# Kernel optimization log

Hardware: AMD Instinct MI355X
Metric: run time of the kernel (lower is better)

The kernel has to match this reference:

```python
"""One inference step (DEPTH layers) of a hybrid decoder with parallel head groups per layer.

Per layer:
  h = RMSNorm(x); z = h @ w_in (one combined projection, columns split among head groups)
  group A: sliding-window (128) grouped-query softmax attention with per-head learned sinks,
           per-head RMS QK-norm, no positional encoding, banded 128-query blocks
  group B: multi-scale retention (per-head decay gamma_h = 1 - 2^(-5-h)), rotary on q/k,
           chunkwise-recurrent form, per-head RMS norm, swish output gate
  x = x + concat(A, B) @ w_out
  x = x + relu(RMSNorm(x) @ w_up)^2 @ w_down

Inputs:
  x_prompt    (BATCH, SEQ, D_MODEL)          positions 0..SEQ-1
  x_sample    (DEC_BATCH, DEC_SEQ, D_MODEL)  positions PAST_LEN..PAST_LEN+DEC_SEQ-1
  cache_k_win (DEPTH, DEC_BATCH, W, ATT_KV_HEADS, ATT_HEAD_DIM)  last W=min(WINDOW,PAST_LEN) keys (post QK-norm)
  cache_v_win (DEPTH, DEC_BATCH, W, ATT_KV_HEADS, ATT_HEAD_DIM)  last W values
  state_ret   (DEPTH, DEC_BATCH, RET_HEADS, RET_DK, RET_DV)      retention state at position PAST_LEN-1
  weights (leading DEPTH axis).
Returns tuple:
  (y_prompt (BATCH, SEQ, D_MODEL),
   y_sample (DEC_BATCH, DEC_SEQ, D_MODEL),
   new_k_win_prompt (DEPTH, BATCH, W, ATT_KV_HEADS, ATT_HEAD_DIM),
   new_v_win_prompt (DEPTH, BATCH, W, ATT_KV_HEADS, ATT_HEAD_DIM),
   new_state_ret_prompt (DEPTH, BATCH, RET_HEADS, RET_DK, RET_DV),
   new_k_win_sample (DEPTH, DEC_BATCH, W, ATT_KV_HEADS, ATT_HEAD_DIM),
   new_v_win_sample (DEPTH, DEC_BATCH, W, ATT_KV_HEADS, ATT_HEAD_DIM),
   new_state_ret_sample (DEPTH, DEC_BATCH, RET_HEADS, RET_DK, RET_DV))
"""
import jax, jax.numpy as jnp
from jax import lax

D_MODEL = 2048
BATCH = 1
SEQ = 8192
DEPTH = 1
DEC_BATCH = 128
DEC_SEQ = 1
PAST_LEN = 8192

ATT_HEADS = 16
ATT_KV_HEADS = 2
ATT_HEAD_DIM = 64
ATT_GROUP = ATT_HEADS // ATT_KV_HEADS
WINDOW = 128
BLOCK = WINDOW
RET_HEADS = 4
RET_DK = 256
RET_DV = 256
RET_CHUNK = 128
ROPE_BASE = 10000.0
D_FF = 4 * D_MODEL
EPS = 1e-6

ATT_WIDTH = ATT_HEADS * ATT_HEAD_DIM
KV_WIDTH = ATT_KV_HEADS * ATT_HEAD_DIM
RET_QK_WIDTH = RET_HEADS * RET_DK
RET_V_WIDTH = RET_HEADS * RET_DV
MIX_WIDTH = ATT_WIDTH + RET_V_WIDTH
IN_WIDTH = ATT_WIDTH + 2 * KV_WIDTH + 2 * RET_QK_WIDTH + 2 * RET_V_WIDTH
IN_SPLITS = (ATT_WIDTH,
             ATT_WIDTH + KV_WIDTH,
             ATT_WIDTH + 2 * KV_WIDTH,
             ATT_WIDTH + 2 * KV_WIDTH + RET_QK_WIDTH,
             ATT_WIDTH + 2 * KV_WIDTH + 2 * RET_QK_WIDTH,
             ATT_WIDTH + 2 * KV_WIDTH + 2 * RET_QK_WIDTH + RET_V_WIDTH)


def _rmsnorm(x, g):
    xf = x.astype(jnp.float32)
    var = jnp.mean(jnp.square(xf), axis=-1, keepdims=True)
    return (xf * lax.rsqrt(var + EPS) * g.astype(jnp.float32)).astype(x.dtype)


def _rotary(x, pos):
    half = x.shape[-1] // 2
    inv = ROPE_BASE ** (-jnp.arange(half, dtype=jnp.float32) / half)
    ang = pos.astype(jnp.float32)[:, None] * inv[None, :]
    cos = jnp.cos(ang)[None, :, None, :]
    sin = jnp.sin(ang)[None, :, None, :]
    xf = x.astype(jnp.float32)
    x1, x2 = xf[..., :half], xf[..., half:]
    return jnp.concatenate([x1 * cos - x2 * sin, x2 * cos + x1 * sin], axis=-1).astype(x.dtype)


def _sink_softmax(s, mask, sinks):
    s = jnp.where(mask, s, -jnp.inf)
    sk = sinks.astype(jnp.float32).reshape(ATT_KV_HEADS, ATT_GROUP)[:, :, None, None]
    m = jnp.maximum(jnp.max(s, axis=-1, keepdims=True), sk)
    p = jnp.exp(s - m)
    return p / (jnp.sum(p, axis=-1, keepdims=True) + jnp.exp(sk - m))


def _swa_prompt(q, k, v, sinks):
    B, L = q.shape[:2]
    nb = L // BLOCK
    qb = q.reshape(B, nb, BLOCK, ATT_KV_HEADS, ATT_GROUP, ATT_HEAD_DIM)
    kb = k.reshape(B, nb, BLOCK, ATT_KV_HEADS, ATT_HEAD_DIM)
    vb = v.reshape(B, nb, BLOCK, ATT_KV_HEADS, ATT_HEAD_DIM)
    shift = ((0, 0), (1, 0), (0, 0), (0, 0), (0, 0))
    kk = jnp.concatenate([jnp.pad(kb[:, :-1], shift), kb], axis=2)
    vv = jnp.concatenate([jnp.pad(vb[:, :-1], shift), vb], axis=2)
    s = jnp.einsum('bnikgd,bnjkd->bnkgij', qb, kk,
                   preferred_element_type=jnp.float32) * (ATT_HEAD_DIM ** -0.5)
    blk = jnp.arange(nb)[:, None]
    qpos = blk * BLOCK + jnp.arange(BLOCK)[None, :]
    kpos = (blk - 1) * BLOCK + jnp.arange(2 * BLOCK)[None, :]
    rel = qpos[:, :, None] - kpos[:, None, :]
    mask = (rel >= 0) & (rel <= WINDOW) & (kpos[:, None, :] >= 0)
    p = _sink_softmax(s, mask[None, :, None, None], sinks)
    o = jnp.einsum('bnkgij,bnjkd->bnikgd', p.astype(v.dtype), vv)
    wb = min(WINDOW, L)
    return o.reshape(B, L, ATT_WIDTH), k[:, L - wb:], v[:, L - wb:]


def _swa_decode(q, k, v, k_buf, v_buf, sinks):
    B, T = q.shape[:2]
    W = k_buf.shape[1]
    kk = jnp.concatenate([k_buf, k], axis=1)
    vv = jnp.concatenate([v_buf, v], axis=1)
    qg = q.reshape(B, T, ATT_KV_HEADS, ATT_GROUP, ATT_HEAD_DIM)
    s = jnp.einsum('btkgd,bjkd->bkgtj', qg, kk,
                   preferred_element_type=jnp.float32) * (ATT_HEAD_DIM ** -0.5)
    qpos = PAST_LEN + jnp.arange(T)
    kpos = jnp.concatenate([PAST_LEN - W + jnp.arange(W), PAST_LEN + jnp.arange(T)])
    rel = qpos[:, None] - kpos[None, :]
    mask = (rel >= 0) & (rel <= WINDOW)
    p = _sink_softmax(s, mask[None, None, None], sinks)
    o = jnp.einsum('bkgtj,bjkd->btkgd', p.astype(v.dtype), vv)
    return o.reshape(B, T, ATT_WIDTH), kk[:, T:], vv[:, T:]


def _retention(q, k, v, s0):
    B, L = q.shape[:2]
    C = RET_CHUNK if L % RET_CHUNK == 0 else L
    n = L // C
    log_g = jnp.log1p(-jnp.exp2(-5.0 - jnp.arange(RET_HEADS, dtype=jnp.float32)))
    idx = jnp.arange(C, dtype=jnp.float32)
    rel = idx[:, None] - idx[None, :]
    dmask = jnp.where(rel[None] >= 0,
                      jnp.exp(log_g[:, None, None] * jnp.maximum(rel, 0.0)[None]), 0.0)
    qc = q.reshape(B, n, C, RET_HEADS, RET_DK)
    kc = k.reshape(B, n, C, RET_HEADS, RET_DK)
    vc = v.reshape(B, n, C, RET_HEADS, RET_DV)
    att = jnp.einsum('bnihd,bnjhd->bnhij', qc, kc) * dmask
    o_intra = jnp.einsum('bnhij,bnjhv->bnihv', att, vc)
    k_dec = kc * jnp.exp(log_g[None, :] * (C - 1.0 - idx)[:, None])[None, None, :, :, None]
    kv = jnp.einsum('bnjhd,bnjhv->bnhdv', k_dec, vc)
    chunk_decay = jnp.exp(log_g * C)[:, None, None]

    def step(s, kv_n):
        return chunk_decay * s + kv_n, s

    s_final, s_prev = lax.scan(step, s0, jnp.moveaxis(kv, 1, 0))
    s_prev = jnp.moveaxis(s_prev, 0, 1)
    q_dec = qc * jnp.exp(log_g[None, :] * (idx + 1.0)[:, None])[None, None, :, :, None]
    o_inter = jnp.einsum('bnihd,bnhdv->bnihv', q_dec, s_prev)
    return (o_intra + o_inter).reshape(B, L, RET_HEADS, RET_DV), s_final


def _layer(x, pos, k_buf, v_buf, s0, ln1_g, w_in, q_norm_g, k_norm_g, attn_sinks,
           ret_norm_g, w_out, ln2_g, w_up, w_down):
    B, L, _ = x.shape
    h = _rmsnorm(x, ln1_g)
    z = h @ w_in
    aq, ak, av, rq, rk, rv, rg = jnp.split(z, IN_SPLITS, axis=-1)
    aq = _rmsnorm(aq.reshape(B, L, ATT_HEADS, ATT_HEAD_DIM), q_norm_g)
    ak = _rmsnorm(ak.reshape(B, L, ATT_KV_HEADS, ATT_HEAD_DIM), k_norm_g)
    av = av.reshape(B, L, ATT_KV_HEADS, ATT_HEAD_DIM)
    if k_buf is None:
        a_out, k_new, v_new = _swa_prompt(aq, ak, av, attn_sinks)
    else:
        a_out, k_new, v_new = _swa_decode(aq, ak, av, k_buf, v_buf, attn_sinks)
    rq = _rotary(rq.reshape(B, L, RET_HEADS, RET_DK), pos)
    rk = _rotary(rk.reshape(B, L, RET_HEADS, RET_DK), pos)
    rv = rv.reshape(B, L, RET_HEADS, RET_DV)
    r_o, s_new = _retention(rq.astype(jnp.float32),
                            rk.astype(jnp.float32) * (RET_DK ** -0.5),
                            rv.astype(jnp.float32), s0.astype(jnp.float32))
    r_o = _rmsnorm(r_o, ret_norm_g.reshape(RET_HEADS, RET_DV)).reshape(B, L, RET_V_WIDTH)
    r_out = r_o.astype(x.dtype) * jax.nn.silu(rg)
    x = x + jnp.concatenate([a_out, r_out], axis=-1) @ w_out
    h2 = _rmsnorm(x, ln2_g)
    x = x + jnp.square(jax.nn.relu(h2 @ w_up)) @ w_down
    return x, k_new, v_new, s_new.astype(x.dtype)


def setup_inputs(seed: int = 0) -> dict:
    key = jax.random.key(seed)
    ks = jax.random.split(key, 16)
    wb = min(WINDOW, PAST_LEN)
    f32 = jnp.float32
    nrm = lambda k, shape, scale: jax.random.normal(k, shape, f32) * scale
    return {
        'x_prompt': nrm(ks[0], (BATCH, SEQ, D_MODEL), 1.0),
        'x_sample': nrm(ks[1], (DEC_BATCH, DEC_SEQ, D_MODEL), 1.0),
        'cache_k_win': nrm(ks[2], (DEPTH, DEC_BATCH, wb, ATT_KV_HEADS, ATT_HEAD_DIM), 1.0),
        'cache_v_win': nrm(ks[3], (DEPTH, DEC_BATCH, wb, ATT_KV_HEADS, ATT_HEAD_DIM), 1.0),
        'state_ret': nrm(ks[4], (DEPTH, DEC_BATCH, RET_HEADS, RET_DK, RET_DV), 0.3),
        'ln1_g': 1.0 + nrm(ks[5], (DEPTH, D_MODEL), 0.02),
        'w_in': nrm(ks[6], (DEPTH, D_MODEL, IN_WIDTH), D_MODEL ** -0.5),
        'q_norm_g': 1.0 + nrm(ks[7], (DEPTH, ATT_HEAD_DIM), 0.02),
        'k_norm_g': 1.0 + nrm(ks[8], (DEPTH, ATT_HEAD_DIM), 0.02),
        'attn_sinks': nrm(ks[9], (DEPTH, ATT_HEADS), 0.5),
        'ret_norm_g': 1.0 + nrm(ks[10], (DEPTH, RET_V_WIDTH), 0.02),
        'w_out': nrm(ks[11], (DEPTH, MIX_WIDTH, D_MODEL), MIX_WIDTH ** -0.5),
        'ln2_g': 1.0 + nrm(ks[12], (DEPTH, D_MODEL), 0.02),
        'w_up': nrm(ks[13], (DEPTH, D_MODEL, D_FF), D_MODEL ** -0.5),
        'w_down': nrm(ks[14], (DEPTH, D_FF, D_MODEL), D_FF ** -0.5),
    }


def reference(x_prompt, x_sample, cache_k_win, cache_v_win, state_ret, ln1_g, w_in, q_norm_g,
              k_norm_g, attn_sinks, ret_norm_g, w_out, ln2_g, w_up, w_down):
    pos_p = jnp.arange(x_prompt.shape[1], dtype=jnp.int32)
    pos_s = PAST_LEN + jnp.arange(x_sample.shape[1], dtype=jnp.int32)
    yp, ys = x_prompt, x_sample
    kp_l, vp_l, sp_l, ks_l, vs_l, ss_l = [], [], [], [], [], []
    s0_p = jnp.zeros((x_prompt.shape[0], RET_HEADS, RET_DK, RET_DV), jnp.float32)
    for l in range(DEPTH):
        w = (ln1_g[l], w_in[l], q_norm_g[l], k_norm_g[l], attn_sinks[l], ret_norm_g[l],
             w_out[l], ln2_g[l], w_up[l], w_down[l])
        yp, kp, vp, sp = _layer(yp, pos_p, None, None, s0_p, *w)
        ys, kn, vn, sn = _layer(ys, pos_s, cache_k_win[l], cache_v_win[l], state_ret[l], *w)
        kp_l.append(kp); vp_l.append(vp); sp_l.append(sp)
        ks_l.append(kn); vs_l.append(vn); ss_l.append(sn)
    return (yp, ys, jnp.stack(kp_l), jnp.stack(vp_l), jnp.stack(sp_l),
            jnp.stack(ks_l), jnp.stack(vs_l), jnp.stack(ss_l))
```

## Files before the change

kernel.hip:

```cpp
#include <hip/hip_runtime.h>
#include <hip/hip_cooperative_groups.h>
#include <cstdio>
#include <cstdint>
namespace cg = cooperative_groups;

#ifndef DUPMASK
#define DUPMASK 0
#endif
#define DI __device__ __forceinline__
#define LAS __attribute__((address_space(3)))
typedef float f32x2 __attribute__((ext_vector_type(2)));
typedef float f32x16 __attribute__((ext_vector_type(16)));
typedef short s16x4 __attribute__((ext_vector_type(4)));
typedef unsigned u32x2 __attribute__((ext_vector_type(2)));
typedef __bf16 bf16x2v __attribute__((ext_vector_type(2)));

constexpr int DM = 2048, LP = 8192, NS = 128, MR = LP + NS  , MP = 8448  ;
constexpr int INW = 5376, FF = 8192;
constexpr int C_AQ = 0, C_AK = 1024, C_AV = 1152, C_RQ = 1280, C_RK = 2304, C_RV = 3328, C_RG = 4352;
constexpr float EPS = 1e-6f;

DI unsigned pk2(float lo, float hi) { f32x2 v = {lo, hi}; return __builtin_bit_cast(unsigned, __builtin_convertvector(v, bf16x2v)); }
DI float bflo(unsigned u) { return __uint_as_float(u << 16); }
DI float bfhi(unsigned u) { return __uint_as_float(u & 0xffff0000u); }
// ... 147 lines not shown
        voffA[i] = (unsigned)(R * K + C) * 2u; voffB[i] = (unsigned)(Rb * K + C) * 2u; }
    const size_t kstep = (size_t)(BK * 2);
    const size_t hstep = (size_t)HALF * K * 2;
    const size_t tstep = 2 * hstep;
    const unsigned ldsw = (unsigned)wid * 1024u;
    const int aoff = lds_byte(wr * 64 + fr, fq * 8), boff = lds_byte(wc * 32 + fr, fq * 8);
#define PG8_SA(b, h) (((b) * 2 + (h)) * HTB)
#define PG8_SB(b, h) ((4 + (b) * 2 + (h)) * HTB)
#define PG8_STAGE(bufoff, gbase, voff) do { _Pragma("unroll") for (int _i = 0; _i < 2; ++_i) \
        __builtin_amdgcn_global_load_lds((const unsigned*)((const char*)(gbase) + (voff)[_i]), (PG8_LAS unsigned*)(lds + (bufoff) + ldsw + _i * 8192), 16, 0, 0); } while (0)
#define PG8_LDA(dst, b, h) do { _Pragma("unroll") for (int m = 0; m < 4; ++m) _Pragma("unroll") for (int k = 0; k < 2; ++k) dst[m][k] = *(const PG8_LAS bf16x8*)(lds + PG8_SA(b, h) + aoff + m * 2048 + k * 1024); } while (0)
#define PG8_LDB(dst, b, h) do { _Pragma("unroll") for (int n = 0; n < 2; ++n) _Pragma("unroll") for (int k = 0; k < 2; ++k) dst[n][k] = *(const PG8_LAS bf16x8*)(lds + PG8_SB(b, h) + boff + n * 2048 + k * 1024); } while (0)
#define PG8_MMA(ai, bj, At, Bt) do { __builtin_amdgcn_s_setprio(1); _Pragma("unroll") for (int m = 0; m < 4; ++m) _Pragma("unroll") for (int n = 0; n < 2; ++n) _Pragma("unroll") for (int k = 0; k < 2; ++k) \
        acc[ai][bj][m][n] = __builtin_amdgcn_mfma_f32_16x16x32_bf16(Bt[n][k], At[m][k], acc[ai][bj][m][n], 0, 0, 0); __builtin_amdgcn_s_setprio(0); } while (0)
#define PG8_WAIT_V(n) asm volatile("s_waitcnt vmcnt(" #n ")" ::: "memory")
#define PG8_WAIT_L(n) asm volatile("s_waitcnt lgkmcnt(" #n ")" ::: "memory")
#define PG8_BAR __builtin_amdgcn_s_barrier()
#define PG8_SCHED __builtin_amdgcn_sched_barrier(0)
    Unit cur, nxt; int ui = 0;
    if (!S.next(0, cur)) return;
    f32x4 acc[2][2][4][2];
#pragma unroll
    for (int a = 0; a < 2; ++a)
#pragma unroll
        for (int b = 0; b < 2; ++b)
#pragma unroll
            for (int m = 0; m < 4; ++m)
#pragma unroll
                for (int n = 0; n < 2; ++n) acc[a][b][m][n] = (f32x4){0.f, 0.f, 0.f, 0.f};
    bf16x8 At[4][2], B0[2][2], B1[2][2];
    const char* cA = (const char*)g.A + (size_t)cur.pm * tstep; const char* cB = (const char*)g.Bt + (size_t)cur.pn * tstep;
    S.a_ready(cur);
    if constexpr (SP2) {
        PG8_STAGE(PG8_SB(0, 0), cB, voffB); PG8_STAGE(PG8_SB(0, 1), cB + hstep, voffB); PG8_STAGE(PG8_SA(0, 0), cA, voffA); PG8_STAGE(PG8_SA(0, 1), cA + hstep, voffA);
        if (wr == 1) PG8_BAR;
        PG8_WAIT_V(2); PG8_BAR;
        PG8_STAGE(PG8_SB(1, 0), cB + kstep, voffB); PG8_STAGE(PG8_SA(1, 0), cA + kstep, voffA); PG8_STAGE(PG8_SB(1, 1), cB + hstep + kstep, voffB);
        PG8_WAIT_V(6); PG8_BAR;
    } else {
        PG8_STAGE(PG8_SB(0, 0), cB, voffB); PG8_STAGE(PG8_SA(0, 0), cA, voffA); PG8_STAGE(PG8_SB(0, 1), cB + hstep, voffB); PG8_STAGE(PG8_SA(0, 1), cA + hstep, voffA);
        if (wr == 1) PG8_BAR;
        PG8_WAIT_V(4); PG8_BAR;
        PG8_STAGE(PG8_SB(1, 0), cB + kstep, voffB); PG8_STAGE(PG8_SA(1, 0), cA + kstep, voffA); PG8_STAGE(PG8_SB(1, 1), cB + hstep + kstep, voffB);
        PG8_WAIT_V(6); PG8_BAR;
    }
    for (;;) {
        const bool has_next = S.next(ui + 1, nxt);
        const char* nA = has_next ? (const char*)g.A + (size_t)nxt.pm * tstep : cA; const char* nB = has_next ? (const char*)g.Bt + (size_t)nxt.pn * tstep : cB;
        for (int t = 0; t < nt; t += 2) {
            const bool last = (t == nt - 2);
            const char* a1 = cA + (size_t)(t + 1) * kstep;
            const char* a2 = last ? nA : cA + (size_t)(t + 2) * kstep; const char* b2 = last ? nB : cB + (size_t)(t + 2) * kstep;
            const char* a3 = a2 + kstep; const char* b3 = b2 + kstep;
            if (last && has_next) S.a_ready(nxt);
            if constexpr (SP2) {
            PG8_LDB(B0, 0, 0); PG8_LDB(B1, 0, 1); PG8_SCHED; PG8_LDA(At, 0, 0); PG8_STAGE(PG8_SA(1, 1), a1 + hstep, voffA);
            PG8_WAIT_V(8); PG8_WAIT_L(0); PG8_BAR; PG8_MMA(0, 0, At, B0); PG8_MMA(0, 1, At, B1); PG8_BAR; PG8_SCHED;
            PG8_LDA(At, 0, 1); PG8_STAGE(PG8_SB(0, 0), b2, voffB); PG8_STAGE(PG8_SB(0, 1), b2 + hstep, voffB); PG8_STAGE(PG8_SA(0, 0), a2, voffA);
            PG8_WAIT_V(8); PG8_WAIT_L(0); PG8_BAR; PG8_MMA(1, 0, At, B0); PG8_MMA(1, 1, At, B1); PG8_BAR; PG8_SCHED;
            PG8_LDB(B0, 1, 0); PG8_LDB(B1, 1, 1); PG8_SCHED; PG8_LDA(At, 1, 0); PG8_STAGE(PG8_SA(0, 1), a2 + hstep, voffA);
            PG8_WAIT_V(8); PG8_WAIT_L(0); PG8_BAR; PG8_MMA(0, 0, At, B0); PG8_MMA(0, 1, At, B1); PG8_BAR; PG8_SCHED;
            PG8_LDA(At, 1, 1); PG8_STAGE(PG8_SB(1, 0), b3, voffB); PG8_STAGE(PG8_SB(1, 1), b3 + hstep, voffB); PG8_STAGE(PG8_SA(1, 0), a3, voffA);
            PG8_WAIT_V(8); PG8_WAIT_L(0); PG8_BAR; PG8_MMA(1, 0, At, B0); PG8_MMA(1, 1, At, B1); PG8_BAR; PG8_SCHED;
            } else {
            PG8_LDB(B0, 0, 0); PG8_SCHED; PG8_LDA(At, 0, 0); PG8_STAGE(PG8_SA(1, 1), a1 + hstep, voffA);
            PG8_WAIT_L(8); PG8_BAR; PG8_WAIT_L(0); PG8_MMA(0, 0, At, B0); PG8_BAR; PG8_SCHED;
            PG8_LDB(B1, 0, 1); PG8_STAGE(PG8_SB(0, 0), b2, voffB);
            PG8_BAR; PG8_WAIT_L(0); PG8_MMA(0, 1, At, B1); PG8_BAR;
            PG8_LDA(At, 0, 1); PG8_STAGE(PG8_SA(0, 0), a2, voffA);
            PG8_BAR; PG8_WAIT_L(0); PG8_MMA(1, 0, At, B0); PG8_BAR; PG8_SCHED;
            PG8_STAGE(PG8_SB(0, 1), b2 + hstep, voffB);
            PG8_WAIT_V(6); PG8_BAR; PG8_MMA(1, 1, At, B1); PG8_BAR;
            PG8_LDB(B0, 1, 0); PG8_SCHED; PG8_LDA(At, 1, 0); PG8_STAGE(PG8_SA(0, 1), a2 + hstep, voffA);
            PG8_WAIT_L(8); PG8_BAR; PG8_WAIT_L(0); PG8_MMA(0, 0, At, B0); PG8_BAR; PG8_SCHED;
            PG8_LDB(B1, 1, 1); PG8_STAGE(PG8_SB(1, 0), b3, voffB);
            PG8_BAR; PG8_WAIT_L(0); PG8_MMA(0, 1, At, B1); PG8_BAR;
            PG8_LDA(At, 1, 1); PG8_STAGE(PG8_SA(1, 0), a3, voffA);
            PG8_BAR; PG8_WAIT_L(0); PG8_MMA(1, 0, At, B0); PG8_BAR; PG8_SCHED;
            PG8_STAGE(PG8_SB(1, 1), b3 + hstep, voffB);
            PG8_WAIT_V(6); PG8_BAR; PG8_MMA(1, 1, At, B1); PG8_BAR;
            }
        }
        if constexpr (ALIGN_EPI) { if (wr == 0) PG8_BAR; }
        if constexpr (!Epi::AFTER_DRAIN) { E(acc, cur, wr, wc, fr, fq); S.done(cur); }
        if (!has_next) break;
#pragma unroll
        for (int a = 0; a < 2; ++a)
#pragma unroll
            for (int b = 0; b < 2; ++b)
#pragma unroll
                for (int m = 0; m < 4; ++m)
#pragma unroll
                    for (int n = 0; n < 2; ++n) acc[a][b][m][n] = (f32x4){0.f, 0.f, 0.f, 0.f};
        cur = nxt; cA = nA; cB = nB; ++ui;
        if constexpr (ALIGN_EPI) { if (wr == 1) PG8_BAR; }
    }
    PG8_WAIT_V(0);
    if constexpr (!ALIGN_EPI) { if (wr == 0) PG8_BAR; }
    PG8_BAR;
    if constexpr (Epi::AFTER_DRAIN) { E.fused(acc, cur, wr, wc, fr, fq, lds, wid, lane); S.done(cur); }
#undef PG8_SA
#undef PG8_SB
#undef PG8_STAGE
#undef PG8_LDA
#undef PG8_LDB
#undef PG8_MMA
#undef PG8_WAIT_V
#undef PG8_WAIT_L
#undef PG8_BAR
#undef PG8_SCHED
}
}

using pg8::bf16_t; using pg8::bf16x8; using pg8::f32x4; using pg8::u32x4;
#define MFMA32(a, b, c) __builtin_amdgcn_mfma_f32_32x32x16_bf16((a), (b), (c), 0, 0, 0)
DI int crow(int reg, int h) { return (reg & 3) + 8 * (reg >> 2) + 4 * h; }
DI float wave_sum(float v) {
#pragma unroll
    for (int o = 1; o < 64; o <<= 1) v += __shfl_xor(v, o);
    return v;
}
DI float wave_max(float v) {
#pragma unroll
    for (int o = 1; o < 64; o <<= 1) v = fmaxf(v, __shfl_xor(v, o));
    return v;
}
DI bf16x8 pack8(const f32x16& x, int s) { u32x4 p; p.x = pk2(x[8 * s], x[8 * s + 1]); p.y = pk2(x[8 * s + 2], x[8 * s + 3]); p.z = pk2(x[8 * s + 4], x[8 * s + 5]); p.w = pk2(x[8 * s + 6], x[8 * s + 7]); return __builtin_bit_cast(bf16x8, p); }
DI bf16x8 cat4(s16x4 lo, s16x4 hi) { return __builtin_shufflevector(lo, hi, 0, 1, 2, 3, 4, 5, 6, 7); }
DI f32x16 zero16() { f32x16 z;
#pragma unroll
    for (int i = 0; i < 16; ++i) z[i] = 0.f;
    return z; }
DI float gamma_of(int h) { return 1.0f - exp2f(-5.0f - (float)h); }

constexpr size_t MiB = 1u << 20;
constexpr size_t WS_WIN = 1 * MiB;
constexpr size_t WS_WOUT = 23 * MiB;
constexpr size_t WS_WUP = 31 * MiB;
constexpr size_t WS_WDN = 63 * MiB;
constexpr size_t WS_H1 = 95 * MiB;
constexpr size_t WS_MIX = 128 * MiB;
constexpr size_t WS_PART = 161 * MiB;
constexpr size_t WS_RSTD2 = 163 * MiB;
constexpr size_t WS_Z = 164 * MiB;
constexpr size_t WS_KV = 252 * MiB;
constexpr size_t WS_SP = 316 * MiB;
constexpr size_t WS_U = 164 * MiB;
constexpr size_t WS_END = 348 * MiB;
static_assert(WS_Z + (size_t)MP * INW * 2 <= WS_KV && WS_U + (size_t)MP * FF * 2 <= WS_END && WS_H1 + (size_t)MP * DM * 2 <= WS_MIX && WS_MIX + (size_t)MP * DM * 2 <= WS_PART, "ws map");
constexpr int LDS_BYTES = 147456;

constexpr size_t O_Y = 0, O_KP = (size_t)MR * DM, O_VP = O_KP + 16384, O_SP = O_VP + 16384, O_KS = O_SP + 262144, O_VS = O_KS + 2097152, O_SS = O_VS + 2097152, O_END = O_SS + 33554432;

DI void p0_transpose_item(const float* W, int K, int N, bf16_t* WT, LAS float* scr, int item, int lane) {
    const int nblk = N / 32, kb = item / nblk, nb = item % nblk, k0 = 64 * kb, n0 = 32 * nb;
#pragma unroll 8
    for (int i = 0; i < 32; ++i) { const int kk = 2 * i + (lane >> 5); scr[kk * 33 + (lane & 31)] = W[(size_t)(k0 + kk) * N + n0 + (lane & 31)]; }
    asm volatile("s_waitcnt lgkmcnt(0)" ::: "memory");
    const int c = lane & 7;
#pragma unroll
    for (int j = 0; j < 4; ++j) { const int n = (lane >> 3) + 8 * j; const LAS float* s = scr + (8 * c) * 33 + n;
        u32x4 o; o.x = pk2(s[0 * 33], s[1 * 33]); o.y = pk2(s[2 * 33], s[3 * 33]); o.z = pk2(s[4 * 33], s[5 * 33]); o.w = pk2(s[6 * 33], s[7 * 33]);
        *(u32x4*)(WT + (size_t)(n0 + n) * K + k0 + 8 * c) = o; }
    asm volatile("s_waitcnt lgkmcnt(0)" ::: "memory");
}
DI void rms_row(const float* xrow, const float* g, bf16_t* orow, int lane) {
    f32x4 v[8]; float s = 0.f;
#pragma unroll
    for (int j = 0; j < 8; ++j) { v[j] = *((const f32x4*)xrow + lane + 64 * j); s += (v[j][0] * v[j][0] + v[j][1] * v[j][1]) + (v[j][2] * v[j][2] + v[j][3] * v[j][3]); }
    const float rstd = rsqrtf(wave_sum(s) * (1.0f / DM) + EPS);
#pragma unroll
    for (int j = 0; j < 8; ++j) { const f32x4 gg = *((const f32x4*)g + lane + 64 * j); u32x2 o; o.x = pk2(v[j][0] * rstd * gg[0], v[j][1] * rstd * gg[1]); o.y = pk2(v[j][2] * rstd * gg[2], v[j][3] * rstd * gg[3]);
        *((u32x2*)orow + lane + 64 * j) = o; }
}

DI void stage_T128x256(LAS unsigned char* img, const bf16_t* src, int tid) {
#pragma unroll
    for (int k = 0; k < 4; ++k) {
        const int it = k * 512 + tid, dgl = it & 3, tpl = (it >> 2) & 15, rest = it >> 6, dg = dgl + 4 * (rest & 7), tp = tpl + 16 * (rest >> 3);
        const bf16_t* p = src + (size_t)(2 * tp) * INW + dg * 8;
        const u32x4 a = *(const u32x4*)p, b = *(const u32x4*)(p + INW);
#pragma unroll
        for (int e = 0; e < 8; ++e) {
            const unsigned lo = (e & 1) ? (a[e >> 1] >> 16) : (a[e >> 1] & 0xffffu), hi = (e & 1) ? (b[e >> 1] & 0xffff0000u) : (b[e >> 1] << 16);
            *(LAS unsigned*)(img + (dg * 8 + e) * 264 + tp * 4) = lo | hi;
        }
    }
}

DI void ret_step1(LAS unsigned char* lds, const bf16_t* Z, float* KV, int n, int h, int tid) {
    LAS unsigned char* Kt = lds; LAS unsigned char* Vt = lds + 256 * 264;
    const int lane = tid & 63, wid = tid >> 6, r = lane & 31, hh = lane >> 5;
    stage_T128x256(Kt, Z + (size_t)(n * 128) * INW + C_RK + h * 256, tid);
    stage_T128x256(Vt, Z + (size_t)(n * 128) * INW + C_RV + h * 256, tid);
    __syncthreads();
    f32x16 acc[8];
#pragma unroll
    for (int i = 0; i < 8; ++i) acc[i] = zero16();
    const int dv0 = wid * 32;
#pragma unroll 2
    for (int s = 0; s < 8; ++s) {
        const LAS unsigned char* pa = Vt + (dv0 + r) * 264 + (16 * s + 8 * hh) * 2;
        const bf16x8 A = cat4(*(const LAS s16x4*)pa, *(const LAS s16x4*)(pa + 8));
#pragma unroll
        for (int dt = 0; dt < 8; ++dt) {
            const LAS unsigned char* pb = Kt + (dt * 32 + r) * 264 + (16 * s + 8 * hh) * 2;
            const bf16x8 B = cat4(*(const LAS s16x4*)pb, *(const LAS s16x4*)(pb + 8));
            acc[dt] = MFMA32(A, B, acc[dt]);
        }
    }
    float* out = KV + ((size_t)(n * 4 + h) * 256 + dv0) * 256;
#pragma unroll
    for (int dt = 0; dt < 8; ++dt)
#pragma unroll
        for (int i = 0; i < 16; ++i) out[(size_t)crow(i, hh) * 256 + dt * 32 + r] = acc[dt][i];
    __syncthreads();
}

DI void ret_scan(const float* KV, bf16_t* SP, float* o_state, int gt, int nthreads) {
    for (int e = gt; e < 65536; e += nthreads) {
        const int h = e >> 14, dv = (e >> 6) & 255, dk4 = (e & 63) * 4;
        const float lg = log1pf(-exp2f(-5.0f - (float)h)), Dc = __expf(128.0f * lg), c1 = __expf(127.0f * lg);
        const size_t base = ((size_t)(h * 256 + dv)) * 256 + dk4;
        f32x4 s = {0.f, 0.f, 0.f, 0.f};
        for (int n0 = 0; n0 < 64; n0 += 8) {
            f32x4 kv[8];
#pragma unroll
            for (int u = 0; u < 8; ++u) kv[u] = *(const f32x4*)(KV + (size_t)(n0 + u) * 262144 + base);
#pragma unroll
            for (int u = 0; u < 8; ++u) { u32x2 o; o.x = pk2(s[0], s[1]); o.y = pk2(s[2], s[3]); *(u32x2*)(SP + (size_t)(n0 + u) * 262144 + base) = o; s = s * Dc + kv[u] * c1; }
        }
#pragma unroll
        for (int j = 0; j < 4; ++j) o_state[((size_t)(h * 256 + dk4 + j)) * 256 + dv] = s[j];
    }
}

DI float silu_f(float x) { return x / (1.0f + __expf(-x)); }

DI void ret_step2(LAS unsigned char* lds, const bf16_t* Z, const bf16_t* SP, bf16_t* MIX, const float* rng, int n, int h, int tid) {
    LAS unsigned char* Kr = lds; LAS unsigned char* Vt = lds + 128 * 528; LAS float* red = (LAS float*)(lds + 128 * 528 + 256 * 264);
    const int lane = tid & 63, wid = tid >> 6, r = lane & 31, hh = lane >> 5;
    const bf16_t* zc = Z + (size_t)(n * 128) * INW;
#pragma unroll
    for (int k = 0; k < 8; ++k) { const int it = k * 512 + tid, row = it >> 5, c = it & 31;
        *(LAS u32x4*)(Kr + row * 528 + c * 16) = *(const u32x4*)(zc + (size_t)row * INW + C_RK + h * 256 + c * 8); }
    stage_T128x256(Vt, zc + C_RV + h * 256, tid);
    const int it_ = wid >> 1, dh = wid & 1;
    bf16x8 qf[16];
    { const bf16_t* qp = zc + (size_t)(32 * it_ + r) * INW + C_RQ + h * 256 + 8 * hh;
#pragma unroll
      for (int s = 0; s < 16; ++s) qf[s] = *(const bf16x8*)(qp + 16 * s); }
    f32x16 acc[4];
#pragma unroll
    for (int i = 0; i < 4; ++i) acc[i] = zero16();
    { const bf16_t* sp = SP + ((size_t)(n * 4 + h) * 256 + 128 * dh + r) * 256 + 8 * hh;
#pragma unroll
      for (int dt = 0; dt < 4; ++dt)
#pragma unroll
          for (int s = 0; s < 16; ++s) { const bf16x8 A = *(const bf16x8*)(sp + (size_t)dt * 32 * 256 + 16 * s); acc[dt] = MFMA32(A, qf[s], acc[dt]); } }
    const float gm = gamma_of(h);
#pragma unroll
    for (int dt = 0; dt < 4; ++dt) acc[dt] = acc[dt] * gm;
    __syncthreads();
    for (int jt = 0; jt <= it_; ++jt) {
        f32x16 X = zero16();
#pragma unroll
        for (int s = 0; s < 16; ++s) { const bf16x8 A = *(const LAS bf16x8*)(Kr + (32 * jt + r) * 528 + (16 * s + 8 * hh) * 2); X = MFMA32(A, qf[s], X); }
        if (jt == it_) {
#pragma unroll
            for (int i = 0; i < 16; ++i) X[i] = (crow(i, hh) > r) ? 0.f : X[i];
        }
#pragma unroll
        for (int s2 = 0; s2 < 2; ++s2) { const bf16x8 xs = pack8(X, s2);
#pragma unroll
            for (int dt = 0; dt < 4; ++dt) { const LAS unsigned char* pa = Vt + (128 * dh + 32 * dt + r) * 264 + (32 * jt + 16 * s2 + 4 * hh) * 2;
                const bf16x8 A = cat4(*(const LAS s16x4*)pa, *(const LAS s16x4*)(pa + 16)); acc[dt] = MFMA32(A, xs, acc[dt]); } }
    }
    float ss = 0.f;
#pragma unroll
    for (int dt = 0; dt < 4; ++dt)
#pragma unroll
        for (int i = 0; i < 16; ++i) ss += acc[dt][i] * acc[dt][i];
    ss += __shfl_xor(ss, 32);
    if (hh == 0) red[wid * 32 + r] = ss;
    __syncthreads();
    const float rstd = rsqrtf((red[wid * 32 + r] + red[(wid ^ 1) * 32 + r]) * (1.0f / 256.0f) + EPS);
    const size_t token = (size_t)n * 128 + 32 * it_ + r;
#pragma unroll
    for (int dt = 0; dt < 4; ++dt)
#pragma unroll
        for (int g4 = 0; g4 < 4; ++g4) {
            const int dv = 128 * dh + 32 * dt + 8 * g4 + 4 * hh;
            const u32x2 gz = *(const u32x2*)(Z + token * INW + C_RG + h * 256 + dv);
            const f32x4 gn = *(const f32x4*)(rng + h * 256 + dv);
            const float y0 = acc[dt][4 * g4 + 0] * rstd * gn[0] * silu_f(bflo(gz.x)), y1 = acc[dt][4 * g4 + 1] * rstd * gn[1] * silu_f(bfhi(gz.x));
            const float y2 = acc[dt][4 * g4 + 2] * rstd * gn[2] * silu_f(bflo(gz.y)), y3 = acc[dt][4 * g4 + 3] * rstd * gn[3] * silu_f(bfhi(gz.y));
            u32x2 o; o.x = pk2(y0, y1); o.y = pk2(y2, y3);
            *(u32x2*)(MIX + token * DM + 1024 + h * 256 + dv) = o;
        }
    __syncthreads();
}

DI void ret_decode_unit(LAS unsigned char* lds, const bf16_t* Z, const float* S0, float* S1, bf16_t* MIX, const float* rng, int b, int h, int tid) {
    LAS float* qv = (LAS float*)lds; LAS float* red = qv + 768;
    const int lane = tid & 63, wid = tid >> 6;
    const bf16_t* zrow = Z + (size_t)(LP + b) * INW;
    if (tid < 256) { qv[tid] = bf2f(zrow[C_RQ + h * 256 + tid]); qv[256 + tid] = bf2f(zrow[C_RK + h * 256 + tid]); qv[512 + tid] = bf2f(zrow[C_RV + h * 256 + tid]); }
    __syncthreads();
    const float gm = gamma_of(h);
    const f32x4 v4 = *(const LAS f32x4*)(qv + 512 + 4 * lane);
    f32x4 acc = {0.f, 0.f, 0.f, 0.f};
    const size_t off = ((size_t)(b * 4 + h) * 256 + wid * 32) * 256 + 4 * lane;
    const float* s0 = S0 + off; float* s1 = S1 + off;
#pragma unroll 1
    for (int rr = 0; rr < 32; rr += 8) {
        f32x4 s[8];
#pragma unroll
// ... 151 lines not shown
    const float sink = sinks[hq];
    const float m = fmaxf(wave_max(fmaxf(s1, s2)), fmaxf(s3, sink));
    const float p1 = __expf(s1 - m), p2 = __expf(s2 - m), p3 = __expf(s3 - m);
    const float denom = wave_sum(p1 + p2) + p3 + __expf(sink - m);
    pw[wid * 132 + lane] = p1; pw[wid * 132 + 64 + lane] = p2; if (lane == 0) pw[wid * 132 + 128] = p3;
    __syncthreads();
    float o = 0.f;
#pragma unroll 3
    for (int j = 0; j < 129; ++j) o += pw[wid * 132 + j] * Vc[j * 64 + lane];
    MIX[(size_t)(LP + b) * DM + hq * 64 + lane] = (bf16_t)(pk2(o / denom, 0.f) & 0xffffu);
    __syncthreads();
}

template <class Epi>
DI void skinny_unit(LAS unsigned char* lds, const bf16_t* A, const bf16_t* Wt, int K, int unit, const Epi& E, int tid) {
    const int lane = tid & 63, wid = tid >> 6, r = lane & 31, hh = lane >> 5;
    const int c0 = (unit >> 1) * 32, r0 = (unit & 1) * 64;
    const int kw = K >> 3;
    const bf16_t* pa = A + (size_t)(r0 + r) * K + wid * kw + 8 * hh;
    const bf16_t* pb = Wt + (size_t)(c0 + r) * K + wid * kw + 8 * hh;
    const size_t a1o = (size_t)32 * K;
    f32x16 acc0 = zero16(), acc1 = zero16();
    bf16x8 b[4], a0[4], a1[4];
#pragma unroll
    for (int s = 0; s < 4; ++s) { b[s] = *(const bf16x8*)(pb + 16 * s); a0[s] = *(const bf16x8*)(pa + 16 * s); a1[s] = *(const bf16x8*)(pa + a1o + 16 * s); }
    for (int k = 64; k < kw; k += 64) {
        bf16x8 nb[4], na0[4], na1[4];
#pragma unroll
        for (int s = 0; s < 4; ++s) { nb[s] = *(const bf16x8*)(pb + k + 16 * s); na0[s] = *(const bf16x8*)(pa + k + 16 * s); na1[s] = *(const bf16x8*)(pa + a1o + k + 16 * s); }
#pragma unroll
        for (int s = 0; s < 4; ++s) { acc0 = MFMA32(a0[s], b[s], acc0); acc1 = MFMA32(a1[s], b[s], acc1); }
#pragma unroll
        for (int s = 0; s < 4; ++s) { b[s] = nb[s]; a0[s] = na0[s]; a1[s] = na1[s]; }
    }
#pragma unroll
    for (int s = 0; s < 4; ++s) { acc0 = MFMA32(a0[s], b[s], acc0); acc1 = MFMA32(a1[s], b[s], acc1); }
    LAS float* red = (LAS float*)lds;
#pragma unroll
    for (int i = 0; i < 16; ++i) { red[(wid * 64 + crow(i, hh)) * 32 + r] = acc0[i]; red[(wid * 64 + 32 + crow(i, hh)) * 32 + r] = acc1[i]; }
    __syncthreads();
    const int row = tid >> 3, c4 = (tid & 7) * 4;
    f32x4 s = {0.f, 0.f, 0.f, 0.f};
#pragma unroll
    for (int w = 0; w < 8; ++w) s += *(const LAS f32x4*)(red + (w * 64 + row) * 32 + c4);
    E(r0 + row, c0 + c4, s);
    __syncthreads();
}
struct SkOut { const float* xs; float* X1s; bf16_t* XGs; const float* g2;
    DI void operator()(int row, int col, f32x4 a) const { const f32x4 v = a + *(const f32x4*)(xs + (size_t)row * DM + col); *(f32x4*)(X1s + (size_t)row * DM + col) = v;
        const f32x4 g = *(const f32x4*)(g2 + col); u32x2 o; o.x = pk2(v[0] * g[0], v[1] * g[1]); o.y = pk2(v[2] * g[2], v[3] * g[3]); *(u32x2*)(XGs + (size_t)row * DM + col) = o; } };
struct SkUp { bf16_t* Us;
    DI void operator()(int row, int col, f32x4 a) const {
#pragma unroll
        for (int e = 0; e < 4; ++e) { a[e] = fmaxf(a[e], 0.f); a[e] *= a[e]; }
        u32x2 o; o.x = pk2(a[0], a[1]); o.y = pk2(a[2], a[3]); *(u32x2*)(Us + (size_t)row * FF + col) = o; } };
struct SkDown { float* Ys; const float* r2s;
    DI void operator()(int row, int col, f32x4 a) const { float* p = Ys + (size_t)row * DM + col; *(f32x4*)p = *(const f32x4*)p + a * r2s[row]; } };

#define RLX_AGENT __ATOMIC_RELAXED, __HIP_MEMORY_SCOPE_AGENT
#define XB_TMO      128
#define XB_XCNT(j)  (256  + 64 * (j))
#define XB_XSUB(j)  (1280 + 64 * (j))
#define XB_XGEN(j)  (2304 + 64 * (j))
#define XB_TOP      3328
#define XB_TOPGEN   3392
#define XCD_BAR_WORDS 3456
#define XB_SPIN_CAP (1u << 18)

__device__ __forceinline__ unsigned xb_ld(unsigned* p)              { return __hip_atomic_load(p, __ATOMIC_RELAXED, __HIP_MEMORY_SCOPE_AGENT); }
__device__ __forceinline__ unsigned xb_add(unsigned* p, unsigned v) { return __hip_atomic_fetch_add(p, v, __ATOMIC_RELAXED, __HIP_MEMORY_SCOPE_AGENT); }
__device__ __forceinline__ unsigned xb_xcc_id() { return (unsigned)__builtin_amdgcn_s_getreg((3 << 11) | 20) & 0xFu; }
#define XB_SPIN(cond, bar) do { unsigned _sp = 0; while (cond) { __builtin_amdgcn_s_sleep(1); \
    if ((++_sp & 255u) == 0u) { if (xb_ld(&(bar)[XB_TMO])) break; if (_sp > XB_SPIN_CAP) { atomicAdd(&(bar)[XB_TMO], 1u); break; } } } } while (0)

struct XcdBarrier {
    unsigned* bar; unsigned x;
    volatile LAS unsigned* st;
};

__device__ __forceinline__ XcdBarrier xcd_barrier_post(unsigned* bar, volatile LAS unsigned* st) {
    XcdBarrier b; b.bar = bar; b.x = xb_xcc_id(); b.st = st;
    if (threadIdx.x == 0) (void)xb_add(&bar[XB_XCNT(b.x)], 1u);
    return b;
}
__device__ __forceinline__ void xcd_barrier_complete(unsigned* bar, unsigned x, unsigned& nloc, unsigned& nx) {
    const unsigned G = gridDim.x * gridDim.y * gridDim.z;
    unsigned sum, cnt, mine, sp = 0u;
    for (;;) {
        sum = 0u; cnt = 0u; mine = 0u;
#pragma unroll
        for (unsigned j = 0; j < 16; ++j) { const unsigned c = xb_ld(&bar[XB_XCNT(j)]); sum += c; cnt += (c > 0u) ? 1u : 0u; mine = (j == x) ? c : mine; }
        if (sum == G) break;
        __builtin_amdgcn_s_sleep(1);
        if ((++sp & 255u) == 0u) { if (xb_ld(&bar[XB_TMO])) break; if (sp > XB_SPIN_CAP) { atomicAdd(&bar[XB_TMO], 1u); break; } }
    }
    nloc = mine > 0u ? mine : 1u; nx = cnt > 0u ? cnt : 1u;
}

__device__ __forceinline__ void xcd_barrier(const XcdBarrier& b) {
    asm volatile("s_waitcnt vmcnt(0)" ::: "memory");
    __syncthreads();
    if (threadIdx.x == 0) {
        unsigned* bar = b.bar;
        __builtin_amdgcn_s_waitcnt(0);
        unsigned nloc = b.st[0], nx = b.st[1];
        if (nloc == 0u) { xcd_barrier_complete(bar, b.x, nloc, nx); b.st[0] = nloc; b.st[1] = nx; }
        const unsigned old = xb_add(&bar[XB_XSUB(b.x)], 1u);
        const unsigned gen = old / nloc;
        if (old + 1u == (gen + 1u) * nloc) {
            __builtin_amdgcn_fence(__ATOMIC_RELEASE, "agent");
            asm volatile("s_waitcnt vmcnt(0)" ::: "memory");
            const unsigned og = xb_add(&bar[XB_TOP], 1u);
            const unsigned tg = og / nx;
            if (og + 1u == (tg + 1u) * nx) xb_add(&bar[XB_TOPGEN], 1u);
            else XB_SPIN(xb_ld(&bar[XB_TOPGEN]) == tg, bar);
            __builtin_amdgcn_fence(__ATOMIC_ACQUIRE, "agent");
            xb_add(&bar[XB_XGEN(b.x)], 1u);
            asm volatile("s_waitcnt vmcnt(0)" ::: "memory");
        } else {
            XB_SPIN(xb_ld(&bar[XB_XGEN(b.x)]) == gen, bar);
            __builtin_amdgcn_fence(__ATOMIC_ACQUIRE, "agent");
            asm volatile("s_waitcnt vmcnt(0)" ::: "memory");
        }
    }
    __syncthreads();
}

struct Args { const float* in[15]; float* out; unsigned char* ws; int ph_lo, ph_hi; };
constexpr int NPH = 8;

__global__ void __launch_bounds__(512, 2) fwd_kernel(Args a) {
    extern __shared__ __attribute__((aligned(16))) unsigned char lds_raw[];
    LAS unsigned char* lds = (LAS unsigned char*)lds_raw;
    cg::grid_group grid = cg::this_grid();
    const int tid = threadIdx.x, lane = tid & 63, wid = __builtin_amdgcn_readfirstlane(tid >> 6);
    const int G = gridDim.x, bx = blockIdx.x;
    unsigned char* ws = a.ws; float* out = a.out;
    const float* x_p = a.in[0]; const float* x_s = a.in[1]; const float* cache_k = a.in[2]; const float* cache_v = a.in[3]; const float* state0 = a.in[4];
    const float* ln1_g = a.in[5]; const float* w_in = a.in[6]; const float* gq = a.in[7]; const float* gk = a.in[8]; const float* sinks = a.in[9];
    const float* rng = a.in[10]; const float* w_out = a.in[11]; const float* ln2_g = a.in[12]; const float* w_up = a.in[13]; const float* w_dn = a.in[14];
    bf16_t* WIN = (bf16_t*)(ws + WS_WIN); bf16_t* WOUT = (bf16_t*)(ws + WS_WOUT); bf16_t* WUP = (bf16_t*)(ws + WS_WUP); bf16_t* WDN = (bf16_t*)(ws + WS_WDN);
    bf16_t* H1 = (bf16_t*)(ws + WS_H1); bf16_t* XG = H1; bf16_t* MIX = (bf16_t*)(ws + WS_MIX); bf16_t* Z = (bf16_t*)(ws + WS_Z); bf16_t* U = (bf16_t*)(ws + WS_U);
    float* PART = (float*)(ws + WS_PART); float* RSTD2 = (float*)(ws + WS_RSTD2); float* KV = (float*)(ws + WS_KV); bf16_t* SP = (bf16_t*)(ws + WS_SP);
    const int lo = a.ph_lo, hi = a.ph_hi;
#define IN(k) (lo <= (k) && (k) < hi)
    volatile LAS unsigned* MISC = (volatile LAS unsigned*)(lds + LDS_BYTES - 64);
    if (tid < 16) MISC[tid] = 0u;
    __syncthreads();
    const XcdBarrier bar = xcd_barrier_post((unsigned*)ws + 1024, MISC + 8);
    if (lo > hi) grid.sync();
#define SEAM(k) do { if (IN(k) && IN((k) + 1)) xcd_barrier(bar); } while (0)

    if (IN(0)) for (int rep_ = 0; rep_ < 1 + ((DUPMASK >> 0) & 1); ++rep_) { if (rep_) xcd_barrier(bar);
        LAS float* scr = (LAS float*)(lds + wid * 16384);
        const int gw = bx * 8 + wid, NGW = G * 8;
        constexpr int I_IN = (DM / 64) * (INW / 32), I_OUT = (DM / 64) * (DM / 32), I_UP = (DM / 64) * (FF / 32), I_DN = (FF / 64) * (DM / 32);
        for (int it = gw; it < I_IN + I_OUT + I_UP + I_DN; it += NGW) {
            int r = it;
            if (r < I_IN) { p0_transpose_item(w_in, DM, INW, WIN, scr, r, lane); continue; } r -= I_IN;
            if (r < I_OUT) { p0_transpose_item(w_out, DM, DM, WOUT, scr, r, lane); continue; } r -= I_OUT;
            if (r < I_UP) { p0_transpose_item(w_up, DM, FF, WUP, scr, r, lane); continue; } r -= I_UP;
            p0_transpose_item(w_dn, FF, DM, WDN, scr, r, lane);
        }
        for (int m = gw; m < MP; m += NGW) {
            if (m < MR) rms_row(m < LP ? x_p + (size_t)m * DM : x_s + (size_t)(m - LP) * DM, ln1_g, H1 + (size_t)m * DM, lane);
            else {
#pragma unroll
                for (int j = 0; j < 8; ++j) *((u32x2*)(H1 + (size_t)m * DM) + lane + 64 * j) = (u32x2){0u, 0u};
            }
        }
    }
    SEAM(0);
    if (IN(1)) for (int rep_ = 0; rep_ < 1 + ((DUPMASK >> 1) & 1); ++rep_) { if (rep_) xcd_barrier(bar);
        pg8::Gemm g{H1, WIN, MP, INW, DM}; pg8::StaticOrder S; S.init(MP, INW, G, bx);
        pg8::EpiIn E{Z};
        pg8::gemm_phase<pg8::EpiIn, pg8::StaticOrder, true, true>(lds, g, S, E);
    }
    SEAM(1);
    if (IN(2)) for (int rep_ = 0; rep_ < 1 + ((DUPMASK >> 2) & 1); ++rep_) { if (rep_) xcd_barrier(bar);
        for (int u = bx; u < 256; u += G) ret_step1(lds, Z, KV, u >> 2, u & 3, tid);
        for (int u = bx; u < 256; u += G) attn_prompt_unit(lds, Z, MIX, gq, gk, sinks, out + O_KP, out + O_VP, u >> 2, (u >> 1) & 1, u & 1, tid);
        for (int u = bx; u < 256; u += G) attn_decode_unit(lds, Z, cache_k, cache_v, MIX, gq, gk, sinks, out + O_KS, out + O_VS, u >> 1, u & 1, tid);
    }
    SEAM(2);
    if (IN(3)) for (int rep_ = 0; rep_ < 1 + ((DUPMASK >> 3) & 1); ++rep_) { if (rep_) xcd_barrier(bar);
        ret_scan(KV, SP, out + O_SP, bx * 512 + tid, G * 512);
        if (G == 256) {
            if (bx < 128) ret_decode_unit(lds, Z, state0, out + O_SS, MIX, rng, bx >> 2, bx & 3, tid);
            else for (int j = 0; j < 3; ++j) { const int u = 128 + 3 * (bx - 128) + j; ret_decode_unit(lds, Z, state0, out + O_SS, MIX, rng, u >> 2, u & 3, tid); }
        } else for (int u = bx; u < 512; u += G) ret_decode_unit(lds, Z, state0, out + O_SS, MIX, rng, u >> 2, u & 3, tid);
    }
    SEAM(3);
    if (IN(4)) for (int rep_ = 0; rep_ < 1 + ((DUPMASK >> 4) & 1); ++rep_) { if (rep_) xcd_barrier(bar);
        for (int u = bx; u < 256; u += G) ret_step2(lds, Z, SP, MIX, rng, u >> 2, u & 3, tid);
    }
    SEAM(4);
    if (IN(5)) for (int rep_ = 0; rep_ < 1 + ((DUPMASK >> 5) & 1); ++rep_) { if (rep_) xcd_barrier(bar);
        pg8::Gemm g{MIX, WOUT, LP, DM, DM}; pg8::StaticOrder S; S.init(LP, DM, G, bx);
        pg8::EpiOut E{x_p, x_s, out + O_Y, XG, ln2_g, PART};
        pg8::gemm_phase<pg8::EpiOut, pg8::StaticOrder, true, true>(lds, g, S, E);
        const SkOut SE{x_s, out + O_Y + (size_t)LP * DM, XG + (size_t)LP * DM, ln2_g};
        for (int u = G - 1 - bx; u < 2 * (DM / 32); u += G) skinny_unit(lds, MIX + (size_t)LP * DM, WOUT, DM, u, SE, tid);
    }
    SEAM(5);
    if (IN(6)) for (int rep_ = 0; rep_ < 1 + ((DUPMASK >> 6) & 1); ++rep_) { if (rep_) xcd_barrier(bar);
        for (int row = bx + G * tid; row < LP; row += G * 512) { float s = 0.f;
#pragma unroll
            for (int j = 0; j < 8; ++j) { const f32x4 p = *(const f32x4*)(PART + (size_t)row * 32 + 4 * j); s += (p[0] + p[1]) + (p[2] + p[3]); }
            RSTD2[row] = 1.0f / (s * (1.0f / DM) + EPS); }
        for (int row = LP + bx * 8 + wid; row < MR; row += G * 8) {
            const float* xr = out + O_Y + (size_t)row * DM; float s = 0.f;
#pragma unroll
            for (int j = 0; j < 8; ++j) { const f32x4 v = *((const f32x4*)xr + lane + 64 * j); s += (v[0] * v[0] + v[1] * v[1]) + (v[2] * v[2] + v[3] * v[3]); }
            s = wave_sum(s); if (lane == 0) RSTD2[row] = 1.0f / (s * (1.0f / DM) + EPS); }
        pg8::Gemm g{XG, WUP, LP, FF, DM}; pg8::StaticOrder S; S.init(LP, FF, G, bx);
        pg8::EpiUp E{U};
        pg8::gemm_phase<pg8::EpiUp, pg8::StaticOrder, true, true>(lds, g, S, E);
        const SkUp SE{U + (size_t)LP * FF};
        for (int u = bx; u < 2 * (FF / 32); u += G) skinny_unit(lds, XG + (size_t)LP * DM, WUP, DM, u, SE, tid);
    }
    SEAM(6);
    if (IN(7)) {
        pg8::Gemm g{U, WDN, LP, DM, FF}; pg8::StaticOrder S; S.init(LP, DM, G, bx);
        pg8::EpiDown E{out + O_Y, RSTD2};
        pg8::gemm_phase<pg8::EpiDown, pg8::StaticOrder, true, true>(lds, g, S, E);
        const SkDown SE{out + O_Y + (size_t)LP * DM, RSTD2 + LP};
        for (int u = G - 1 - bx; u < 2 * (DM / 32); u += G) skinny_unit(lds, U + (size_t)LP * FF, WDN, FF, u, SE, tid);
    }
#undef IN
#undef SEAM
}

#ifndef N_LAUNCHES
#define N_LAUNCHES 1
#endif
extern "C" void kernel_launch(void* const* d_in, const int* in_sizes, int n_in, void* d_out, int out_size, void* d_ws, size_t ws_size, hipStream_t stream) {
    static int grid = 0;
    if (grid == 0) {
        if (n_in != 15 || (size_t)out_size != O_END || ws_size < WS_END) { fprintf(stderr, "kernel_launch: unexpected shapes (n_in %d out %d ws %zu)\n", n_in, out_size, ws_size); grid = -1; return; }
        int dev = 0, cus = 0, per_cu = 0;
        (void)hipGetDevice(&dev); (void)hipDeviceGetAttribute(&cus, hipDeviceAttributeMultiprocessorCount, dev);
        if (hipFuncSetAttribute((const void*)fwd_kernel, hipFuncAttributeMaxDynamicSharedMemorySize, LDS_BYTES) != hipSuccess) { fprintf(stderr, "kernel_launch: hipFuncSetAttribute failed\n"); grid = -1; return; }
        (void)hipOccupancyMaxActiveBlocksPerMultiprocessor(&per_cu, (const void*)fwd_kernel, 512, LDS_BYTES);
        (void)hipGetLastError();
        if (per_cu < 1) { fprintf(stderr, "kernel_launch: occupancy query says %d blocks per CU\n", per_cu); }
        grid = cus > 0 ? cus : 256;
    }
    if (grid < 0) return;
    if (hipMemsetAsync(d_ws, 0, 65536, stream) != hipSuccess) { fprintf(stderr, "kernel_launch: memset failed\n"); return; }
    Args a{};
    for (int i = 0; i < 15; ++i) a.in[i] = (const float*)d_in[i];
    a.out = (float*)d_out; a.ws = (unsigned char*)d_ws;
    if (N_LAUNCHES == 1) {
        a.ph_lo = 0; a.ph_hi = NPH;
        void* args[] = {&a};
        hipError_t e = hipLaunchCooperativeKernel((const void*)fwd_kernel, dim3(grid), dim3(512), args, LDS_BYTES, stream);
        if (e != hipSuccess) fprintf(stderr, "cooperative launch failed: %s (grid %d)\n", hipGetErrorString(e), grid);
    } else {
        for (int p = 0; p < NPH; ++p) { a.ph_lo = p; a.ph_hi = p + 1; hipLaunchKernelGGL(fwd_kernel, dim3(grid), dim3(512), LDS_BYTES, stream, a); }
    }
}
```

Baseline: 1.021 ms.

## Defer non-input weight conversion into idle blocks of the input GEMM phase

Phase 0 now converts only w_in to transposed bf16. The w_out, w_up and w_down conversions move into phase 1 and run on blocks that sit idle in the last round of the input GEMM tile schedule. The transpose loop is also restructured so each wave issues two items' vectorized nontemporal loads before the LDS stores, giving more memory-level parallelism. This shortens the serial phase 0 by overlapping weight conversion with GEMM tail imbalance. The cost is a larger per-wave LDS scratch, and blocks with zero idle slots may still stretch phase 1.

Result: faster. 998.0 us (-2.2%).

```diff
diff --git a/kernel.hip b/kernel.hip
--- a/kernel.hip
+++ b/kernel.hip
@@ -323,17 +323,40 @@
 
 constexpr size_t O_Y = 0, O_KP = (size_t)MR * DM, O_VP = O_KP + 16384, O_SP = O_VP + 16384, O_KS = O_SP + 262144, O_VS = O_KS + 2097152, O_SS = O_VS + 2097152, O_END = O_SS + 33554432;
 
-DI void p0_transpose_item(const float* W, int K, int N, bf16_t* WT, LAS float* scr, int item, int lane) {
-    const int nblk = N / 32, kb = item / nblk, nb = item % nblk, k0 = 64 * kb, n0 = 32 * nb;
-#pragma unroll 8
-    for (int i = 0; i < 32; ++i) { const int kk = 2 * i + (lane >> 5); scr[kk * 33 + (lane & 31)] = W[(size_t)(k0 + kk) * N + n0 + (lane & 31)]; }
+struct TItem { const float* W; bf16_t* WT; int K, N, item; };
+DI void p0_load(const TItem& t, f32x4 (&v)[8], int lane) {
+    const int nblk = t.N / 32, kb = t.item / nblk, nb = t.item % nblk, k0 = 64 * kb, n0 = 32 * nb, c = lane & 7, rr = lane >> 3;
+#pragma unroll
+    for (int i = 0; i < 8; ++i) v[i] = __builtin_nontemporal_load((const f32x4*)(t.W + (size_t)(k0 + 8 * i + rr) * t.N + n0 + 4 * c));
+}
+DI void p0_store(const TItem& t, const f32x4 (&v)[8], LAS float* scr, int lane) {
+    const int nblk = t.N / 32, kb = t.item / nblk, nb = t.item % nblk, k0 = 64 * kb, n0 = 32 * nb, c = lane & 7, rr = lane >> 3;
+#pragma unroll
+    for (int i = 0; i < 8; ++i) { LAS float* d = scr + (8 * i + rr) * 33 + 4 * c; d[0] = v[i][0]; d[1] = v[i][1]; d[2] = v[i][2]; d[3] = v[i][3]; }
     asm volatile("s_waitcnt lgkmcnt(0)" ::: "memory");
-    const int c = lane & 7;
 #pragma unroll
     for (int j = 0; j < 4; ++j) { const int n = (lane >> 3) + 8 * j; const LAS float* s = scr + (8 * c) * 33 + n;
         u32x4 o; o.x = pk2(s[0 * 33], s[1 * 33]); o.y = pk2(s[2 * 33], s[3 * 33]); o.z = pk2(s[4 * 33], s[5 * 33]); o.w = pk2(s[6 * 33], s[7 * 33]);
-        *(u32x4*)(WT + (size_t)(n0 + n) * K + k0 + 8 * c) = o; }
+        *(u32x4*)(t.WT + (size_t)(n0 + n) * t.K + k0 + 8 * c) = o; }
     asm volatile("s_waitcnt lgkmcnt(0)" ::: "memory");
+}
+struct ResIn { const float* w; bf16_t* wt; DI TItem operator()(int it) const { return TItem{w, wt, DM, INW, it}; } };
+struct ResRest { const float* w_out; const float* w_up; const float* w_dn; bf16_t* WOUT; bf16_t* WUP; bf16_t* WDN;
+    DI TItem operator()(int it) const { constexpr int I_OUT = (DM / 64) * (DM / 32), I_UP = (DM / 64) * (FF / 32); int r = it;
+        if (r < I_OUT) return TItem{w_out, WOUT, DM, DM, r}; r -= I_OUT;
+        if (r < I_UP) return TItem{w_up, WUP, DM, FF, r}; r -= I_UP;
+        return TItem{w_dn, WDN, FF, DM, r}; } };
+template <class Resolve>
+DI void p0_convert(const Resolve R, int first, int stride, int total, LAS float* scr, int lane) {
+    for (int it = first; it < total; it += 2 * stride) {
+        const bool two = it + stride < total;
+        const TItem t0 = R(it), t1 = R(two ? it + stride : it);
+        f32x4 v0[8], v1[8];
+        p0_load(t0, v0, lane);
+        if (two) p0_load(t1, v1, lane);
+        p0_store(t0, v0, scr, lane);
+        if (two) p0_store(t1, v1, scr + 64 * 33, lane);
+    }
 }
 DI void rms_row(const float* xrow, const float* g, bf16_t* orow, int lane) {
     f32x4 v[8]; float s = 0.f;
@@ -791,16 +814,10 @@
 #define SEAM(k) do { if (IN(k) && IN((k) + 1)) xcd_barrier(bar); } while (0)
 
     if (IN(0)) for (int rep_ = 0; rep_ < 1 + ((DUPMASK >> 0) & 1); ++rep_) { if (rep_) xcd_barrier(bar);
-        LAS float* scr = (LAS float*)(lds + wid * 16384);
+        LAS float* scr = (LAS float*)(lds + wid * 17408);
         const int gw = bx * 8 + wid, NGW = G * 8;
-        constexpr int I_IN = (DM / 64) * (INW / 32), I_OUT = (DM / 64) * (DM / 32), I_UP = (DM / 64) * (FF / 32), I_DN = (FF / 64) * (DM / 32);
-        for (int it = gw; it < I_IN + I_OUT + I_UP + I_DN; it += NGW) {
-            int r = it;
-            if (r < I_IN) { p0_transpose_item(w_in, DM, INW, WIN, scr, r, lane); continue; } r -= I_IN;
-            if (r < I_OUT) { p0_transpose_item(w_out, DM, DM, WOUT, scr, r, lane); continue; } r -= I_OUT;
-            if (r < I_UP) { p0_transpose_item(w_up, DM, FF, WUP, scr, r, lane); continue; } r -= I_UP;
-            p0_transpose_item(w_dn, FF, DM, WDN, scr, r, lane);
-        }
+        constexpr int I_IN = (DM / 64) * (INW / 32);
+        p0_convert(ResIn{w_in, WIN}, gw, NGW, I_IN, scr, lane);
         for (int m = gw; m < MP; m += NGW) {
             if (m < MR) rms_row(m < LP ? x_p + (size_t)m * DM : x_s + (size_t)(m - LP) * DM, ln1_g, H1 + (size_t)m * DM, lane);
             else {
@@ -814,6 +831,15 @@
         pg8::Gemm g{H1, WIN, MP, INW, DM}; pg8::StaticOrder S; S.init(MP, INW, G, bx);
         pg8::EpiIn E{Z};
         pg8::gemm_phase<pg8::EpiIn, pg8::StaticOrder, true, true>(lds, g, S, E);
+        {
+            constexpr int NT = (MP / 256) * (INW / 256); const int rounds = (NT + G - 1) / G, first_idle = NT - (rounds - 1) * G;
+            const int nidle = (first_idle < G) ? (G - first_idle) : G, me = (first_idle < G) ? (bx - first_idle) : bx;
+            if (me >= 0) {
+                LAS float* scr = (LAS float*)(lds + wid * 17408);
+                constexpr int I_OUT = (DM / 64) * (DM / 32), I_UP = (DM / 64) * (FF / 32), I_DN = (FF / 64) * (DM / 32);
+                p0_convert(ResRest{w_out, w_up, w_dn, WOUT, WUP, WDN}, me * 8 + wid, nidle * 8, I_OUT + I_UP + I_DN, scr, lane);
+            }
+        }
     }
     SEAM(1);
     if (IN(2)) for (int rep_ = 0; rep_ < 1 + ((DUPMASK >> 2) & 1); ++rep_) { if (rep_) xcd_barrier(bar);
```
